# Kernel tuning notes

Hardware: AMD Instinct MI355X
Metric: run time of the kernel (lower is better)

The kernel has to match this reference:

```python
import jax, jax.numpy as jnp
from jax import lax

D_MODEL = 1024
BATCH = 4
SEQ = 4096
DEPTH = 2
DEC_BATCH = 128
DEC_SEQ = 8
PAST_LEN = 16384

N_MIXERS = 2
N_ATTN_LAYERS = (DEPTH + 1) // 2
N_RET_LAYERS = DEPTH // 2
PLE_DIM = 256
ROPE_THETA = 10000.0
NORM_EPS = 1e-6
NEG_INF = -1e30
WINDOW = 128
ATTN_HEADS = 16
ATTN_KV_HEADS = 4
ATTN_HEAD_DIM = 64
ATTN_GROUP = ATTN_HEADS // ATTN_KV_HEADS
ATTN_Q_DIM = ATTN_HEADS * ATTN_HEAD_DIM
ATTN_KV_DIM = ATTN_KV_HEADS * ATTN_HEAD_DIM
ATTN_IN_DIM = 2 * ATTN_Q_DIM + 2 * ATTN_KV_DIM
RET_HEADS = 4
RET_QK_DIM = D_MODEL // RET_HEADS
RET_V_DIM = 2 * RET_QK_DIM
RET_VW = RET_HEADS * RET_V_DIM
RET_IN_DIM = 2 * D_MODEL + 2 * RET_VW
RET_CHUNK = 128


def rms_norm(x, g):
    xf = x.astype(jnp.float32)
    y = xf * lax.rsqrt(jnp.mean(xf * xf, axis=-1, keepdims=True) + NORM_EPS)
    return (y * g.astype(jnp.float32)).astype(x.dtype)


def rope(x, pos):
    half = x.shape[-1] // 2
    inv = ROPE_THETA ** (-jnp.arange(half, dtype=jnp.float32) / half)
    ang = pos.astype(jnp.float32)[:, None] * inv[None, :]
    cos = jnp.cos(ang)[None, :, None, :]
    sin = jnp.sin(ang)[None, :, None, :]
    xf = x.astype(jnp.float32)
    x1, x2 = xf[..., :half], xf[..., half:]
    return jnp.concatenate([x1 * cos - x2 * sin, x2 * cos + x1 * sin], axis=-1).astype(x.dtype)


def sink_softmax(s, sink, mask):
    s = jnp.where(mask, s, NEG_INF)
    m = jnp.maximum(jnp.max(s, axis=-1, keepdims=True), sink)
    p = jnp.exp(s - m)
    return p / (jnp.sum(p, axis=-1, keepdims=True) + jnp.exp(sink - m))


def swa_project(h, w_in, pos):
    B, T, _ = h.shape
    z = h @ w_in
    q, k, v, g = jnp.split(z, [ATTN_Q_DIM, ATTN_Q_DIM + ATTN_KV_DIM, ATTN_Q_DIM + 2 * ATTN_KV_DIM], axis=-1)
    q = rope(q.reshape(B, T, ATTN_HEADS, ATTN_HEAD_DIM), pos)
    k = rope(k.reshape(B, T, ATTN_KV_HEADS, ATTN_HEAD_DIM), pos)
    v = v.reshape(B, T, ATTN_KV_HEADS, ATTN_HEAD_DIM)
    return q, k, v, g


def swa_prompt(h, w_in, sinks, w_out):
    B, T, _ = h.shape
    nb = T // WINDOW
    q, k, v, g = swa_project(h, w_in, jnp.arange(T))
    qb = q.reshape(B, nb, WINDOW, ATTN_KV_HEADS, ATTN_GROUP, ATTN_HEAD_DIM)
    kb = k.reshape(B, nb, WINDOW, ATTN_KV_HEADS, ATTN_HEAD_DIM)
    vb = v.reshape(B, nb, WINDOW, ATTN_KV_HEADS, ATTN_HEAD_DIM)
    kp = jnp.concatenate([jnp.zeros_like(kb[:, :1]), kb], axis=1)
    vp = jnp.concatenate([jnp.zeros_like(vb[:, :1]), vb], axis=1)
    k_band = jnp.concatenate([kp[:, :-1], kp[:, 1:]], axis=2)
    v_band = jnp.concatenate([vp[:, :-1], vp[:, 1:]], axis=2)
    s = jnp.einsum('bnqkgd,bnskd->bnkgqs', qb, k_band, preferred_element_type=jnp.float32) * (ATTN_HEAD_DIM ** -0.5)
    qi = jnp.arange(WINDOW)[:, None] + WINDOW
    kj = jnp.arange(2 * WINDOW)[None, :]
    diff = qi - kj
    band = (diff >= 0) & (diff < WINDOW)
    not_before_start = (jnp.arange(nb)[:, None, None] > 0) | (kj[None] >= WINDOW)
    mask = (band[None] & not_before_start)[None, :, None, None]
    sink = sinks.astype(jnp.float32).reshape(ATTN_KV_HEADS, ATTN_GROUP, 1, 1)
    p = sink_softmax(s, sink, mask).astype(v.dtype)
    o = jnp.einsum('bnkgqs,bnskd->bnqkgd', p, v_band).reshape(B, T, ATTN_Q_DIM)
    y = (o * jax.nn.silu(g)) @ w_out
    return y, k[:, T - WINDOW:], v[:, T - WINDOW:]


def swa_sample(h, k_buf, v_buf, w_in, sinks, w_out):
    B, L, _ = h.shape
    pos = PAST_LEN + jnp.arange(L)
    q, k, v, g = swa_project(h, w_in, pos)
    kc = jnp.concatenate([k_buf, k], axis=1)
    vc = jnp.concatenate([v_buf, v], axis=1)
    kpos = jnp.concatenate([PAST_LEN - WINDOW + jnp.arange(WINDOW), pos])
    diff = pos[:, None] - kpos[None, :]
    mask = ((diff >= 0) & (diff < WINDOW))[None, None, None]
    qg = q.reshape(B, L, ATTN_KV_HEADS, ATTN_GROUP, ATTN_HEAD_DIM)
    s = jnp.einsum('bqkgd,bskd->bkgqs', qg, kc, preferred_element_type=jnp.float32) * (ATTN_HEAD_DIM ** -0.5)
    sink = sinks.astype(jnp.float32).reshape(ATTN_KV_HEADS, ATTN_GROUP, 1, 1)
    p = sink_softmax(s, sink, mask).astype(vc.dtype)
    o = jnp.einsum('bkgqs,bskd->bqkgd', p, vc).reshape(B, L, ATTN_Q_DIM)
    y = (o * jax.nn.silu(g)) @ w_out
    return y, kc[:, -WINDOW:], vc[:, -WINDOW:]


def ret_log_gamma():
    return jnp.log1p(-(2.0 ** (-5.0 - jnp.arange(RET_HEADS, dtype=jnp.float32))))


def ret_project(h, w_in, pos):
    B, T, _ = h.shape
    z = h @ w_in
    q, k, v, g = jnp.split(z, [D_MODEL, 2 * D_MODEL, 2 * D_MODEL + RET_VW], axis=-1)
    q = rope(q.reshape(B, T, RET_HEADS, RET_QK_DIM), pos)
    k = rope(k.reshape(B, T, RET_HEADS, RET_QK_DIM), pos) * (RET_QK_DIM ** -0.5)
    v = v.reshape(B, T, RET_HEADS, RET_V_DIM)
    return q, k, v, g


def retention_chunk(state, q, k, v, lg):
    L = q.shape[1]
    q = q.astype(jnp.float32)
    k = k.astype(jnp.float32)
    v = v.astype(jnp.float32)
    idx = jnp.arange(L, dtype=jnp.float32)
    diff = idx[:, None] - idx[None, :]
    dmask = jnp.where(diff[None] >= 0, jnp.exp(jnp.maximum(diff, 0.0)[None] * lg[:, None, None]), 0.0)
    a = jnp.einsum('bqhd,bshd->bhqs', q, k) * dmask[None]
    inner = jnp.einsum('bhqs,bshe->bqhe', a, v)
    cross = jnp.einsum('bqhd,bhde->bqhe', q, state) * jnp.exp((idx + 1.0)[:, None] * lg[None])[None, :, :, None]
    k_dec = k * jnp.exp((L - 1.0 - idx)[:, None] * lg[None])[None, :, :, None]
    new_state = jnp.exp(L * lg)[None, :, None, None] * state + jnp.einsum('bshd,bshe->bhde', k_dec, v)
    return new_state, inner + cross


def ret_output(o, g, w_out, dtype):
    B, T = o.shape[0], o.shape[1]
    mu = jnp.mean(o, axis=-1, keepdims=True)
    var = jnp.mean(jnp.square(o - mu), axis=-1, keepdims=True)
    on = ((o - mu) * lax.rsqrt(var + NORM_EPS)).reshape(B, T, RET_VW).astype(dtype)
    return (on * jax.nn.silu(g)) @ w_out


def ret_prompt(h, w_in, w_out):
    B, T, _ = h.shape
    nc = T // RET_CHUNK
    q, k, v, g = ret_project(h, w_in, jnp.arange(T))
    lg = ret_log_gamma()
    to_chunks = lambda a: jnp.moveaxis(a.reshape(B, nc, RET_CHUNK, a.shape[2], a.shape[3]), 1, 0)

    def step(state, qkv):
        qc, kc, vc = qkv
        return retention_chunk(state, qc, kc, vc, lg)

    state0 = jnp.zeros((B, RET_HEADS, RET_QK_DIM, RET_V_DIM), jnp.float32)
    state, o = lax.scan(step, state0, (to_chunks(q), to_chunks(k), to_chunks(v)))
    o = jnp.moveaxis(o, 0, 1).reshape(B, T, RET_HEADS, RET_V_DIM)
    return ret_output(o, g, w_out, h.dtype), state


def ret_sample(h, state, w_in, w_out):
    L = h.shape[1]
    q, k, v, g = ret_project(h, w_in, PAST_LEN + jnp.arange(L))
    new_state, o = retention_chunk(state.astype(jnp.float32), q, k, v, ret_log_gamma())
    return ret_output(o, g, w_out, h.dtype), new_state.astype(state.dtype)


def residual_update(x, y, p, g_post, w_ple, w_gate):
    x = x + rms_norm(y, g_post)
    return x + jax.nn.sigmoid(x @ w_gate) * (p @ w_ple)


def setup_inputs(seed: int = 0) -> dict:
    key = jax.random.key(seed)
    ks = jax.random.split(key, 18)
    f32 = jnp.float32
    nrm = lambda k, shape, scale: jax.random.normal(k, shape, f32) * scale
    return {
        'x_prompt': nrm(ks[0], (BATCH, SEQ, D_MODEL), 1.0),
        'x_sample': nrm(ks[1], (DEC_BATCH, DEC_SEQ, D_MODEL), 1.0),
        'cache_k_win': nrm(ks[2], (N_ATTN_LAYERS, DEC_BATCH, WINDOW, ATTN_KV_HEADS, ATTN_HEAD_DIM), 1.0),
        'cache_v_win': nrm(ks[3], (N_ATTN_LAYERS, DEC_BATCH, WINDOW, ATTN_KV_HEADS, ATTN_HEAD_DIM), 1.0),
        'state_ret': nrm(ks[4], (N_RET_LAYERS, DEC_BATCH, RET_HEADS, RET_QK_DIM, RET_V_DIM), 0.1),
        'p_prompt': nrm(ks[5], (DEPTH, BATCH, SEQ, PLE_DIM), 1.0),
        'p_sample': nrm(ks[6], (DEPTH, DEC_BATCH, DEC_SEQ, PLE_DIM), 1.0),
        'pre_norm': 1.0 + nrm(ks[7], (DEPTH, D_MODEL), 0.1),
        'post_norm': 1.0 + nrm(ks[8], (DEPTH, D_MODEL), 0.1),
        'w_in_attn': nrm(ks[9], (N_ATTN_LAYERS, D_MODEL, ATTN_IN_DIM), D_MODEL ** -0.5),
        'attn_sinks': nrm(ks[10], (N_ATTN_LAYERS, ATTN_HEADS), 0.5),
        'w_out_attn': nrm(ks[11], (N_ATTN_LAYERS, ATTN_Q_DIM, D_MODEL), ATTN_Q_DIM ** -0.5),
        'w_in_ret': nrm(ks[12], (N_RET_LAYERS, D_MODEL, RET_IN_DIM), D_MODEL ** -0.5),
        'w_out_ret': nrm(ks[13], (N_RET_LAYERS, RET_VW, D_MODEL), RET_VW ** -0.5),
        'w_ple': nrm(ks[14], (DEPTH, PLE_DIM, D_MODEL), PLE_DIM ** -0.5),
        'w_ple_gate': nrm(ks[15], (DEPTH, D_MODEL, D_MODEL), D_MODEL ** -0.5),
    }


def reference(x_prompt, x_sample, cache_k_win, cache_v_win, state_ret, p_prompt, p_sample,
              pre_norm, post_norm, w_in_attn, attn_sinks, w_out_attn, w_in_ret, w_out_ret,
              w_ple, w_ple_gate):
    xp, xs = x_prompt, x_sample
    kwp, vwp, kws, vws, srp, srs = [], [], [], [], [], []
    for i in range(DEPTH):
        j = i // N_MIXERS
        hp = rms_norm(xp, pre_norm[i])
        hs = rms_norm(xs, pre_norm[i])
        if i % N_MIXERS == 0:
            yp, kp, vp = swa_prompt(hp, w_in_attn[j], attn_sinks[j], w_out_attn[j])
            ys, kn, vn = swa_sample(hs, cache_k_win[j], cache_v_win[j], w_in_attn[j], attn_sinks[j], w_out_attn[j])
            kwp.append(kp); vwp.append(vp); kws.append(kn); vws.append(vn)
        else:
            yp, sp = ret_prompt(hp, w_in_ret[j], w_out_ret[j])
            ys, sn = ret_sample(hs, state_ret[j], w_in_ret[j], w_out_ret[j])
            srp.append(sp.astype(state_ret.dtype)); srs.append(sn)
        xp = residual_update(xp, yp, p_prompt[i], post_norm[i], w_ple[i], w_ple_gate[i])
        xs = residual_update(xs, ys, p_sample[i], post_norm[i], w_ple[i], w_ple_gate[i])
    k_win_prompt = jnp.stack(kwp)
    v_win_prompt = jnp.stack(vwp)
    k_win_sample = jnp.stack(kws)
    v_win_sample = jnp.stack(vws)
    ret_state_prompt = jnp.stack(srp)
    ret_state_sample = jnp.stack(srs)
    return (xp, xs, k_win_prompt, v_win_prompt, k_win_sample, v_win_sample, ret_state_prompt, ret_state_sample)
```

## Files before the change

kernel.hip:

```cpp
#include <hip/hip_runtime.h>
#include <hip/hip_cooperative_groups.h>
#include <cstdio>
#include <cstdint>
namespace cg = cooperative_groups;

#define LAS __attribute__((address_space(3)))
typedef unsigned short bf16_t;
typedef short bf16x8 __attribute__((ext_vector_type(8)));
typedef float f32x4 __attribute__((ext_vector_type(4)));
typedef float f32x2 __attribute__((ext_vector_type(2)));
typedef unsigned u32x2 __attribute__((ext_vector_type(2)));
typedef unsigned u32x4 __attribute__((ext_vector_type(4)));

constexpr int MP = 16384, MS = 1024, MT = MP + MS;
constexpr int NT = 512;
#define REP_P0 1
#define REP_GIN 1
#define REP_ATT 1
#define REP_RA 1
#define REP_SYNC 0
#define REP_R3 1
#define REP_SCAN 1
#define REP_ROW 1
#define REP_GN1 1
// ... 105 lines not shown
            const unsigned og = xb_add(&bar[XB_TOP], 1u);
            const unsigned tg = og / nx;
            if (og + 1u == (tg + 1u) * nx) xb_add(&bar[XB_TOPGEN], 1u);
            else XB_SPIN(xb_ld(&bar[XB_TOPGEN]) == tg, bar);
            __builtin_amdgcn_fence(__ATOMIC_ACQUIRE, "agent");
            xb_add(&bar[XB_XGEN(b.x)], 1u);
            asm volatile("s_waitcnt vmcnt(0)" ::: "memory");
        } else {
            XB_SPIN(xb_ld(&bar[XB_XGEN(b.x)]) == gen, bar);
            __builtin_amdgcn_fence(__ATOMIC_ACQUIRE, "agent");
            asm volatile("s_waitcnt vmcnt(0)" ::: "memory");
        }
    }
    __syncthreads();
}

namespace pg8 {
constexpr int BM = 256, BK = 64, HALF = 128, HTB = HALF * BK * 2, STAGE_BYTES = 8 * HTB, NXCD = 8, WGM = 8;
__host__ __device__ __forceinline__ int lds_byte(int r, int c) { const int st = (r >> 4) * 2 + (c >> 5), rr = r & 15, cc = c & 31, ob = rr * 64 + cc * 2; return st * 1024 + (ob ^ (((ob >> 9) & 1) << 5)); }
__host__ __device__ __forceinline__ void stage_rc(int b, int& R, int& C) { const int st = b / 1024, sb = b % 1024, swz = sb ^ (((sb >> 9) & 1) << 5); R = (st >> 1) * 16 + swz / 64; C = (st & 1) * 32 + (swz % 64) / 2; }
struct Unit { int pm, pn; };
struct Gemm { const bf16_t* A; const bf16_t* Bt; int M, N, K; };
struct StaticOrder {
    int nM, nN, nwg, G, c;
    __host__ __device__ void init(int M, int N, int G_, int c_) { nM = M / BM; nN = N / BM; nwg = nM * nN; G = G_; c = c_; }
    __host__ __device__ bool next(int i, Unit& u) const {
        const long L = (long)i * G + c; if (L >= nwg) return false;
        int wgid = (int)L; { const int q = nwg / NXCD, r = nwg % NXCD, xcd = wgid % NXCD, off = wgid / NXCD; wgid = (xcd < r ? xcd * (q + 1) : r * (q + 1) + (xcd - r) * q) + off; }
        const int nig = WGM * nN, gid = wgid / nig, fm = gid * WGM, gsz = (nM - fm) < WGM ? (nM - fm) : WGM;
        u.pm = fm + ((wgid % nig) % gsz); u.pn = (wgid % nig) / gsz; return true;
    }
};

template <class Epi>
__device__ __forceinline__ void gemm_phase(LAS unsigned char* lds, const Gemm g, const StaticOrder& S, const Epi& E) {
    const int tid = otid(), wid = __builtin_amdgcn_readfirstlane(tid >> 6), lane = tid & 63, wr = wid >> 2, wc = wid & 3, fr = lane & 15, fq = lane >> 4;
    const int K = g.K, nt = K / BK;
    unsigned voffA[2], voffB[2];
#pragma unroll
    for (int i = 0; i < 2; ++i) { int R, C; stage_rc(tid * 16 + i * 8192, R, C); voffA[i] = (unsigned)(R * K + C) * 2u; voffB[i] = voffA[i]; }
    const size_t kstep = (size_t)(BK * 2);
    const size_t hstep = (size_t)HALF * K * 2;
    const size_t tstep = 2 * hstep;
    const unsigned ldsw = (unsigned)wid * 1024u;
    const int aoff = lds_byte(wr * 64 + fr, fq * 8), boff = lds_byte(wc * 32 + fr, fq * 8);
#define PG8_SA(b, h) (((b) * 2 + (h)) * HTB)
#define PG8_SB(b, h) ((4 + (b) * 2 + (h)) * HTB)
#define PG8_STAGE(bufoff, gbase, voff) do { _Pragma("unroll") for (int _i = 0; _i < 2; ++_i) \
        __builtin_amdgcn_global_load_lds((const unsigned*)((const char*)(gbase) + (voff)[_i]), (LAS unsigned*)(lds + (bufoff) + ldsw + _i * 8192), 16, 0, 0); } while (0)
#define PG8_LDA(dst, b, h) do { _Pragma("unroll") for (int m = 0; m < 4; ++m) _Pragma("unroll") for (int k = 0; k < 2; ++k) dst[m][k] = *(const LAS bf16x8*)(lds + PG8_SA(b, h) + aoff + m * 2048 + k * 1024); } while (0)
#define PG8_LDB(dst, b, h) do { _Pragma("unroll") for (int n = 0; n < 2; ++n) _Pragma("unroll") for (int k = 0; k < 2; ++k) dst[n][k] = *(const LAS bf16x8*)(lds + PG8_SB(b, h) + boff + n * 2048 + k * 1024); } while (0)
#define PG8_MMA(ai, bj, At, Bt) do { __builtin_amdgcn_s_setprio(1); _Pragma("unroll") for (int m = 0; m < 4; ++m) _Pragma("unroll") for (int n = 0; n < 2; ++n) _Pragma("unroll") for (int k = 0; k < 2; ++k) \
        acc[ai][bj][m][n] = __builtin_amdgcn_mfma_f32_16x16x32_bf16(Bt[n][k], At[m][k], acc[ai][bj][m][n], 0, 0, 0); __builtin_amdgcn_s_setprio(0); } while (0)
#define PG8_WAIT_V(n) asm volatile("s_waitcnt vmcnt(" #n ")" ::: "memory")
#define PG8_WAIT_L(n) asm volatile("s_waitcnt lgkmcnt(" #n ")" ::: "memory")
#define PG8_BAR __builtin_amdgcn_s_barrier()
#define PG8_SCHED __builtin_amdgcn_sched_barrier(0)
#define PG8_PTRS(u, pa, pb) do { const char* _a = (const char*)g.A + (size_t)(u).pm * tstep; const char* _b = (const char*)g.Bt + (size_t)(u).pn * tstep; if (Epi::swap(u)) { pa = _b; pb = _a; } else { pa = _a; pb = _b; } } while (0)
    Unit cur, nxt; int ui = 0;
    if (!S.next(0, cur)) return;
    f32x4 acc[2][2][4][2];
#pragma unroll
    for (int a = 0; a < 2; ++a)
#pragma unroll
        for (int b = 0; b < 2; ++b)
#pragma unroll
            for (int m = 0; m < 4; ++m)
#pragma unroll
// ... 512 lines not shown
    const int tid = otid(), w = tid >> 6, lane = tid & 63, l16 = lane & 15, g = lane >> 4;
    for (int it = blockIdx.x; it < 512; it += G) {
        const int c = it & 31, h = (it >> 5) & 3, b = it >> 7;
        const float lg = ret_lg(h);
        const size_t tok0 = (size_t)b * 4096 + c * 128;
        __syncthreads();
#pragma unroll
        for (int i = 0; i < 8; ++i) { const int ch = tid + 512 * i, s = ch >> 5, c8 = (ch & 31) * 8; const size_t src = (tok0 + s) * 1024 + h * 256 + c8;
            *(LAS u32x4*)(Qs + s * 264 + c8) = *(const u32x4*)(Zq + src); *(LAS u32x4*)(Ks + s * 264 + c8) = *(const u32x4*)(Zk + src); }
        __syncthreads();
        const int i_row = 16 * w + l16;
#pragma unroll
        for (int nt = 0; nt < 8; ++nt) {
            f32x4 a = {0.f, 0.f, 0.f, 0.f};
            if (nt <= w) {
#pragma unroll
                for (int ks = 0; ks < 8; ++ks) { const bf16x8 kf = *(const LAS bf16x8*)(Ks + (16 * nt + l16) * 264 + ks * 32 + g * 8), qf = *(const LAS bf16x8*)(Qs + i_row * 264 + ks * 32 + g * 8);
                    a = __builtin_amdgcn_mfma_f32_16x16x32_bf16(kf, qf, a, 0, 0, 0); }
#pragma unroll
                for (int r = 0; r < 4; ++r) { const int s = 16 * nt + 4 * g + r; a[r] = (s <= i_row) ? a[r] * __expf((float)(i_row - s) * lg) : 0.f; }
            }
            *(u32x2*)(ABUF + ((size_t)it * 128 + i_row) * 128 + 16 * nt + 4 * g) = pk4(a);
        }
        { const int d = tid & 255, sg0 = tid >> 8;
#pragma unroll
          for (int k = 0; k < 8; ++k) { const int s0 = 8 * (sg0 + 2 * k); float v[8];
#pragma unroll
              for (int jj = 0; jj < 8; ++jj) v[jj] = bf2f(Ks[(s0 + jj) * 264 + d]) * __expf((float)(127 - s0 - jj) * lg);
              u32x4 wv; wv.x = cvt_pk_bf16(v[0], v[1]); wv.y = cvt_pk_bf16(v[2], v[3]); wv.z = cvt_pk_bf16(v[4], v[5]); wv.w = cvt_pk_bf16(v[6], v[7]);
              *(u32x4*)(KDT + ((size_t)it * 256 + d) * 128 + s0) = wv; } }
    }
}

__device__ __forceinline__ void ret_scan_unit(LAS unsigned char* lds, int u, const bf16_t* __restrict__ vTp, const bf16_t* __restrict__ KDT, bf16_t* __restrict__ SC, float* __restrict__ out) {
    LAS bf16_t* VT = (LAS bf16_t*)lds;
    LAS bf16_t* ST = (LAS bf16_t*)(lds + 2 * 64 * 136 * 2);
    const int tid = otid(), w = tid >> 6, lane = tid & 63, l16 = lane & 15, g = lane >> 4;
    const int xcd = u & 7, jj = u >> 3, bh = xcd * 2 + (jj >> 3), es = jj & 7, h = bh & 3;
    const float lg = ret_lg(h), g128 = __expf(128.f * lg);
    __syncthreads();
    const bf16_t* vrow = vTp + ((size_t)bh * 512 + es * 64 + (tid >> 3)) * 4096 + (tid & 7) * 16;
    LAS bf16_t* vdst = VT + (tid >> 3) * 136 + (tid & 7) * 16;
    { const u32x4 a = *(const u32x4*)vrow, bq = *(const u32x4*)(vrow + 8); *(LAS u32x4*)vdst = a; *(LAS u32x4*)(vdst + 8) = bq; }
    f32x4 sacc[2][4];
#pragma unroll
    for (int dt = 0; dt < 2; ++dt)
#pragma unroll
        for (int et = 0; et < 4; ++et) sacc[dt][et] = (f32x4){0.f, 0.f, 0.f, 0.f};
    const bf16_t* kptr = KDT + ((size_t)bh * 32 * 256 + 32 * w + l16) * 128 + 8 * g;
    bf16_t* scp = SC + (((size_t)bh * 32) * 512 + es * 64 + (tid >> 5)) * 256 + (tid & 31) * 8;
    bf16x8 kf[2][4], kn[2][4];
#pragma unroll
    for (int dt = 0; dt < 2; ++dt)
#pragma unroll
        for (int ks = 0; ks < 4; ++ks) { kf[dt][ks] = *(const bf16x8*)(kptr + dt * 2048 + 32 * ks); kn[dt][ks] = kf[dt][ks]; }
    __syncthreads();
    for (int c = 0; c < 32; ++c) {
        const int buf = c & 1;
        u32x4 nv0 = {0u, 0u, 0u, 0u}, nv1 = {0u, 0u, 0u, 0u};
        if (c < 31) { nv0 = *(const u32x4*)(vrow + (c + 1) * 128); nv1 = *(const u32x4*)(vrow + (c + 1) * 128 + 8);
#pragma unroll
            for (int dt = 0; dt < 2; ++dt)
#pragma unroll
                for (int ks = 0; ks < 4; ++ks) kn[dt][ks] = *(const bf16x8*)(kptr + (size_t)(c + 1) * 256 * 128 + dt * 2048 + 32 * ks); }
        if (c > 0) {
#pragma unroll
            for (int k = 0; k < 4; ++k) { const u32x4 sv = *(const LAS u32x4*)(ST + (((c - 1) & 1) * 64 + (tid >> 5) + 16 * k) * 264 + (tid & 31) * 8);
                *(u32x4*)(scp + (size_t)c * 512 * 256 + (size_t)(16 * k) * 256) = sv; } }
        asm volatile("" ::: "memory");
        const LAS bf16_t* VTb = VT + buf * 64 * 136;
#pragma unroll
        for (int dt = 0; dt < 2; ++dt)
#pragma unroll
            for (int et = 0; et < 4; ++et) sacc[dt][et] *= g128;
#pragma unroll
        for (int et = 0; et < 4; ++et)
#pragma unroll
            for (int ks = 0; ks < 4; ++ks) { const bf16x8 vf = *(const LAS bf16x8*)(VTb + (16 * et + l16) * 136 + 32 * ks + 8 * g);
#pragma unroll
                for (int dt = 0; dt < 2; ++dt) sacc[dt][et] = __builtin_amdgcn_mfma_f32_16x16x32_bf16(kf[dt][ks], vf, sacc[dt][et], 0, 0, 0); }
        if (c < 31) {
#pragma unroll
            for (int dt = 0; dt < 2; ++dt)
#pragma unroll
                for (int et = 0; et < 4; ++et) *(LAS u32x2*)(ST + (buf * 64 + 16 * et + l16) * 264 + 32 * w + 16 * dt + 4 * g) = pk4(sacc[dt][et]);
            LAS bf16_t* d2 = vdst + (buf ^ 1) * 64 * 136; *(LAS u32x4*)d2 = nv0; *(LAS u32x4*)(d2 + 8) = nv1;
        }
        lds_barrier();
#pragma unroll
        for (int dt = 0; dt < 2; ++dt)
#pragma unroll
            for (int ks = 0; ks < 4; ++ks) kf[dt][ks] = kn[dt][ks];
    }
#pragma unroll
    for (int dt = 0; dt < 2; ++dt)
#pragma unroll
        for (int et = 0; et < 4; ++et)
#pragma unroll
            for (int r = 0; r < 4; ++r) out[OFF_RSP + ((size_t)bh * 256 + 32 * w + 16 * dt + 4 * g + r) * 512 + es * 64 + 16 * et + l16] = sacc[dt][et][r];
}

__device__ __forceinline__ void ret_out_items(LAS unsigned char* lds, const bf16_t* __restrict__ Zq, const bf16_t* __restrict__ vTp, const bf16_t* __restrict__ ABUF, const bf16_t* __restrict__ SC, bf16_t* __restrict__ ORET, int G) {
    LAS bf16_t* VS = (LAS bf16_t*)lds;
    LAS bf16_t* SS = (LAS bf16_t*)(lds + 2 * 64 * 136 * 2);
    for (int it = blockIdx.x; it < 512; it += G) {
        const int tid = otid(), w = tid >> 6, lane = tid & 63, l16 = lane & 15, g = lane >> 4;
        const int bh = it >> 5, c = it & 31, b = bh >> 2, h = bh & 3;
        const float lg = ret_lg(h), gi = __expf((float)(16 * w + l16 + 1) * lg);
        bf16x8 af[4], qf[8];
        { const bf16_t* aptr = ABUF + (((size_t)bh * 32 + c) * 128 + 16 * w + l16) * 128 + 8 * g;
          const bf16_t* qptr = Zq + ((size_t)b * 4096 + c * 128 + 16 * w + l16) * 1024 + h * 256 + 8 * g;
#pragma unroll
          for (int ks = 0; ks < 4; ++ks) af[ks] = *(const bf16x8*)(aptr + 32 * ks);
#pragma unroll
          for (int kd = 0; kd < 8; ++kd) qf[kd] = *(const bf16x8*)(qptr + 32 * kd); }
        const bf16_t* vsrc = vTp + ((size_t)bh * 512 + (tid >> 4)) * 4096 + c * 128 + (tid & 15) * 8;
        const bf16_t* ssrc = SC + (((size_t)bh * 32 + c) * 512 + (tid >> 5)) * 256 + (tid & 31) * 8;
        LAS bf16_t* vd = VS + (tid >> 4) * 136 + (tid & 15) * 8; LAS bf16_t* sd = SS + (tid >> 5) * 264 + (tid & 31) * 8;
        LAS bf16_t* OW = (LAS bf16_t*)(lds + 2 * 64 * 136 * 2 + 2 * 64 * 264 * 2) + w * (16 * 72);
        bf16_t* optr = ORET + ((size_t)b * 4096 + c * 128 + 16 * w + (lane >> 3)) * 2048 + h * 512 + (lane & 7) * 8;
        u32x4 rv[2], rs[4];
#pragma unroll
        for (int j = 0; j < 2; ++j) rv[j] = *(const u32x4*)(vsrc + (size_t)(32 * j) * 4096);
#pragma unroll
        for (int j = 0; j < 4; ++j) rs[j] = *(const u32x4*)(ssrc + (size_t)(16 * j) * 256);
        __syncthreads();
#pragma unroll
        for (int j = 0; j < 2; ++j) *(LAS u32x4*)(vd + 32 * j * 136) = rv[j];
#pragma unroll
        for (int j = 0; j < 4; ++j) *(LAS u32x4*)(sd + 16 * j * 264) = rs[j];
        __syncthreads();
        for (int es = 0; es < 8; ++es) {
            const int buf = es & 1;
            if (es < 7) {
#pragma unroll
                for (int j = 0; j < 2; ++j) rv[j] = *(const u32x4*)(vsrc + (size_t)((es + 1) * 64 + 32 * j) * 4096);
#pragma unroll
                for (int j = 0; j < 4; ++j) rs[j] = *(const u32x4*)(ssrc + (size_t)((es + 1) * 64 + 16 * j) * 256);
            }
            asm volatile("" ::: "memory");
            const LAS bf16_t* VSb = VS + buf * 64 * 136; const LAS bf16_t* SSb = SS + buf * 64 * 264;
#pragma unroll
            for (int et = 0; et < 4; ++et) {
                f32x4 oin = {0.f, 0.f, 0.f, 0.f}, ocr = {0.f, 0.f, 0.f, 0.f};
#pragma unroll
                for (int ks = 0; ks < 4; ++ks) { const bf16x8 vf = *(const LAS bf16x8*)(VSb + (16 * et + l16) * 136 + 32 * ks + 8 * g); oin = __builtin_amdgcn_mfma_f32_16x16x32_bf16(vf, af[ks], oin, 0, 0, 0); }
                if (c > 0) {
#pragma unroll
                    for (int kd = 0; kd < 8; ++kd) { const bf16x8 sf = *(const LAS bf16x8*)(SSb + (16 * et + l16) * 264 + 32 * kd + 8 * g); ocr = __builtin_amdgcn_mfma_f32_16x16x32_bf16(sf, qf[kd], ocr, 0, 0, 0); }
                }
                *(LAS u32x2*)(OW + l16 * 72 + 16 * et + 4 * g) = pk4(oin + ocr * gi);
            }
            asm volatile("s_waitcnt lgkmcnt(0)" ::: "memory");
#pragma unroll
            for (int k = 0; k < 2; ++k) { const u32x4 ov = *(const LAS u32x4*)(OW + ((lane >> 3) + 8 * k) * 72 + (lane & 7) * 8); *(u32x4*)(optr + (size_t)(8 * k) * 2048 + es * 64) = ov; }
            asm volatile("" ::: "memory");
            if (es < 7) {
#pragma unroll
                for (int j = 0; j < 2; ++j) *(LAS u32x4*)(vd + ((buf ^ 1) * 64 + 32 * j) * 136) = rv[j];
#pragma unroll
                for (int j = 0; j < 4; ++j) *(LAS u32x4*)(sd + ((buf ^ 1) * 64 + 16 * j) * 264) = rs[j];
            }
            lds_barrier();
        }
    }
}

__device__ __forceinline__ void ret_sample(LAS unsigned char* lds, const Params& P, const bf16_t* __restrict__ Zq, const bf16_t* __restrict__ Zk, const bf16_t* __restrict__ vTs, bf16_t* __restrict__ ORET, unsigned* ctr, unsigned* done, unsigned target) {
    LAS float* qs = (LAS float*)lds;
    LAS float* kds = qs + 2048;
    LAS float* A8 = kds + 2048;
    LAS float* red = A8 + 64;
    volatile LAS int* slot = (volatile LAS int*)(lds + LDS_BYTES - 32);
    for (;;) {
        const int tid = otid();
        __syncthreads();
        if (tid == 0) *slot = (done && xb_ld(done) >= target) ? 512 : (int)atomicAdd(ctr, 1u);
        __syncthreads();
        const int it = *slot;
        if (it >= 512) break;
        const int bs = it >> 2, h = it & 3;
        const float lg = ret_lg(h), g8 = __expf(8.f * lg), ig8 = __expf(-8.f * lg);
#pragma unroll
        for (int k = 0; k < 4; ++k) { const int e = tid + 512 * k, i = e >> 8, d = e & 255; const size_t src = (size_t)(MP + bs * 8 + i) * 1024 + h * 256 + d;
            qs[d * 8 + i] = bf2f(Zq[src]) * __expf((float)(i + 1) * lg); kds[d * 8 + i] = bf2f(Zk[src]) * __expf((float)(7 - i) * lg); }
        __syncthreads();
        if (tid < 64) { const int i = tid >> 3, s = tid & 7; float a = 0.f;
            if (s <= i) { for (int d = 0; d < 256; ++d) a += qs[d * 8 + i] * kds[d * 8 + s]; a *= ig8; }
            A8[tid] = a; }
        const int eg = tid & 127, dp = tid >> 7, e0 = 4 * eg;
        f32x4 vq[8];
#pragma unroll
        for (int jj = 0; jj < 4; ++jj) { const u32x4 wv = *(const u32x4*)(vTs + ((size_t)((bs * 4 + h) * 512 + e0 + jj)) * 8);
            vq[0][jj] = bflo(wv.x); vq[1][jj] = bfhi(wv.x); vq[2][jj] = bflo(wv.y); vq[3][jj] = bfhi(wv.y); vq[4][jj] = bflo(wv.z); vq[5][jj] = bfhi(wv.z); vq[6][jj] = bflo(wv.w); vq[7][jj] = bfhi(wv.w); }
        f32x4 cr[8];
#pragma unroll
        for (int i = 0; i < 8; ++i) cr[i] = (f32x4){0.f, 0.f, 0.f, 0.f};
        const size_t sbase = ((size_t)(bs * 4 + h) * 256 + dp * 64) * 512 + e0;
// ... 96 lines not shown
        if (t < 3584) { TILE_DESC(t, Wc, Wtc, Kc, Nc, pc, tlc); TILE_LOAD(Wc, Nc, pc, tlc, r); }
        for (; t < 3584; t += G) {
            __syncthreads();
#pragma unroll
            for (int i = 0; i < 8; ++i) T[(kq + 8 * i) * 65 + nn] = r[i];
            __syncthreads();
            const int ntn = Nc >> 6, n0 = (tlc % ntn) * 64, k0 = (tlc / ntn) * 64; bf16_t* Wto = Wtc; const int Ko = Kc;
            if (t + G < 3584) { TILE_DESC(t + G, Wc, Wtc, Kc, Nc, pc, tlc); TILE_LOAD(Wc, Nc, pc, tlc, r); }
#pragma unroll
            for (int i = 0; i < 4; ++i) { const int n2 = nq + 16 * i; *(unsigned*)(Wto + (size_t)(n0 + n2) * Ko + k0 + kk2) = cvt_pk_bf16(T[kk2 * 65 + n2], T[(kk2 + 1) * 65 + n2]); }
        }
        __syncthreads();
#undef TILE_DESC
#undef TILE_LOAD
    }
    for (int e = blockIdx.x * NT + tid; e < 4104 * 160; e += G * NT) {
        const int pi = e / 160, f = e % 160; const int pos = pi < 4096 ? pi : 16384 + (pi - 4096);
        if (f < 32) { const float inv = powf(10000.f, -(float)f / 32.f), ang = (float)pos * inv; TABA[((size_t)pi * 32 + f) * 2] = cosf(ang); TABA[((size_t)pi * 32 + f) * 2 + 1] = sinf(ang); }
        else { const int f2 = f - 32; const float inv = powf(10000.f, -(float)f2 / 128.f), ang = (float)pos * inv; TABR[((size_t)pi * 128 + f2) * 2] = cosf(ang); TABR[((size_t)pi * 128 + f2) * 2 + 1] = sinf(ang); }
    }
    for (int e = blockIdx.x * NT + tid; e < 2 * MT * 64; e += G * NT) {
        const int i = e / (MT * 64), rem = e % (MT * 64), row = rem >> 6, c4 = (rem & 63) * 4;
        const float* src = row < MP ? P.p_prompt + ((size_t)i * MP + row) * 256 + c4 : P.p_sample + ((size_t)i * MS + row - MP) * 256 + c4;
        *(u32x2*)(PB + ((size_t)i * MT + row) * 256 + c4) = pk4(*(const f32x4*)src);
    }
    rms_rows(P.x_prompt, P.x_sample, P.pre_norm, H, G);
}
    if (P.ws == nullptr) grid.sync();
    GSYNC();

for (int rep_ = 0; rep_ < REP_GIN; ++rep_) {
    { pg8::Gemm g{H, WT_IN_ATTN, MT, 2560, 1024}; SO.init(MT, 2560, G, blockIdx.x);
      EpiInAttn E{ZQ, ZK, ZG, VTP, VTS, TABA, P.out}; pg8::gemm_phase(lds, g, SO, E); }
    { pg8::Gemm g{PB, WT_PLE, MP, 1024, 256}; SO.init(MP, 1024, G, blockIdx.x);
      EpiB16 E{PLE, 1024}; pg8::gemm_phase(lds, g, SO, E);
      skinny_gemm(lds, PB + (size_t)MP * 256, WT_PLE, 256, SkB16{PLE + (size_t)MP * 1024}, G); }
}
    GSYNC();

for (int rep_ = 0; rep_ < REP_ATT; ++rep_) {
    attn_prompt(lds, ZQ, ZK, ZG, VTP, P.sinks, OG, G);
    attn_sample(lds, P, ZQ, ZK, ZG, VTS, OG, G);
}
    GSYNC();

for (int rep_ = 0; rep_ < REP_GN1; ++rep_) {
    { pg8::Gemm g{OG, WT_OUT_ATTN, MP, 1024, 1024}; SO.init(MP, 1024, G, blockIdx.x); EpiB16 E{Y, 1024}; pg8::gemm_phase(lds, g, SO, E);
      skinny_gemm(lds, OG + (size_t)MP * 1024, WT_OUT_ATTN, 1024, SkB16{Y + (size_t)MP * 1024}, G); }
}
    GSYNC();
for (int rep_ = 0; rep_ < REP_ROW; ++rep_) {
    resid_rows<false>(P.x_prompt, P.x_sample, nullptr, Y, P.post_norm, H, G);
}
    GSYNC();
for (int rep_ = 0; rep_ < REP_GN1; ++rep_) {
    { pg8::Gemm g{H, WT_GATE, MP, 1024, 1024}; SO.init(MP, 1024, G, blockIdx.x); EpiGate<true> E{H, PLE, nullptr, X2}; pg8::gemm_phase(lds, g, SO, E);
      skinny_gemm(lds, H + (size_t)MP * 1024, WT_GATE, 1024, SkGate<true>{H + (size_t)MP * 1024, PLE + (size_t)MP * 1024, nullptr, X2 + (size_t)MP * 1024}, G); }
}
    GSYNC();
for (int rep_ = 0; rep_ < REP_ROW; ++rep_) {
    rms_rows_b16(X2, P.pre_norm + 1024, H, G);
}
    GSYNC();
for (int rep_ = 0; rep_ < REP_GIN; ++rep_) {
    { pg8::Gemm g{H, WT_IN_RET, MT, 6144, 1024}; SO.init(MT, 6144, G, blockIdx.x);
      EpiInRet E{ZQ, ZK, ZG, VTP, VTS, TABR}; pg8::gemm_phase(lds, g, SO, E); }
    { pg8::Gemm g{PB + (size_t)MT * 256, WT_PLE + 1024 * 256, MP, 1024, 256}; SO.init(MP, 1024, G, blockIdx.x);
      EpiB16 E{PLE, 1024}; pg8::gemm_phase(lds, g, SO, E);
      skinny_gemm(lds, PB + (size_t)MT * 256 + (size_t)MP * 256, WT_PLE + 1024 * 256, 256, SkB16{PLE + (size_t)MP * 1024}, G); }
}
    GSYNC();
for (int rep_ = 0; rep_ < REP_RA; ++rep_) {
    ret_A(lds, ZQ, ZK, ABUF, KDT, G);
}
    GSYNC();
    { unsigned* ctr = (unsigned*)(ws + WS_BAR + 14336); unsigned* done = ctr + 64;
      const unsigned nscan = G < 128 ? (unsigned)G : 128u;
      if (blockIdx.x < 128) { for (int rep_ = 0; rep_ < REP_SCAN; ++rep_) for (int u = blockIdx.x; u < 128; u += G) ret_scan_unit(lds, u, VTP, KDT, SC, P.out); if (tid == 0) xb_add(done, 1u); }
      else ret_sample(lds, P, ZQ, ZK, VTS, ORET, ctr, done, nscan);
      GSYNC();
      for (int rep_ = 0; rep_ < REP_R3; ++rep_) ret_out_items(lds, ZQ, VTP, ABUF, SC, ORET, G);
      ret_sample(lds, P, ZQ, ZK, VTS, ORET, ctr, nullptr, 0u); }
for (int rep_ = 0; rep_ < REP_SYNC; ++rep_) GSYNC();
    GSYNC();
for (int rep_ = 0; rep_ < REP_ROW; ++rep_) {
    ret_gnorm(ORET, ZG, OG, G);
}
    GSYNC();
for (int rep_ = 0; rep_ < REP_GN1; ++rep_) {
    { pg8::Gemm g{OG, WT_OUT_RET, MP, 1024, 2048}; SO.init(MP, 1024, G, blockIdx.x); EpiB16 E{Y, 1024}; pg8::gemm_phase(lds, g, SO, E);
      skinny_gemm(lds, OG + (size_t)MP * 2048, WT_OUT_RET, 2048, SkB16{Y + (size_t)MP * 1024}, G); }
}
    GSYNC();
for (int rep_ = 0; rep_ < REP_ROW; ++rep_) {
    resid_rows<true>(nullptr, nullptr, X2, Y, P.post_norm + 1024, H, G);
}
    GSYNC();
for (int rep_ = 0; rep_ < REP_GN1; ++rep_) {
    { pg8::Gemm g{H, WT_GATE + 1024 * 1024, MP, 1024, 1024}; SO.init(MP, 1024, G, blockIdx.x); EpiGate<false> E{H, PLE, P.out, nullptr}; pg8::gemm_phase(lds, g, SO, E);
      skinny_gemm(lds, H + (size_t)MP * 1024, WT_GATE + 1024 * 1024, 1024, SkGate<false>{H + (size_t)MP * 1024, PLE + (size_t)MP * 1024, P.out + (size_t)MP * 1024, nullptr}, G); }
}
}

extern "C" void kernel_launch(void* const* d_in, const int* in_sizes, int n_in, void* d_out, int out_size, void* d_ws, size_t ws_size, hipStream_t stream) {
    static int grid_blocks = 0;
    if (!grid_blocks) {
        int dev = 0, cus = 0, per_cu = 0;
        hipGetDevice(&dev);
        hipDeviceGetAttribute(&cus, hipDeviceAttributeMultiprocessorCount, dev);
        hipFuncSetAttribute((const void*)hybrid_fwd, hipFuncAttributeMaxDynamicSharedMemorySize, LDS_BYTES);
        hipOccupancyMaxActiveBlocksPerMultiprocessor(&per_cu, (const void*)hybrid_fwd, NT, LDS_BYTES);
        if (per_cu < 1) per_cu = 1;
        if (per_cu > 1) per_cu = 1;
        grid_blocks = cus * per_cu;
// ... 13 lines not shown
```

Before: 1.213 ms.

## Fuse retention scan with output computation and use tail scheduling for PLE GEMMs

The retention chunk scan now produces the intra-chunk and cross-chunk outputs inline, using the running state kept in LDS. This removes the separate ret_out_items pass, the SC state spill to global memory and one grid sync. The trade-off is that only 128 blocks do the fused sequential work while the other blocks run the sample path. In addition, when the grid has 256 blocks, the PLE GEMMs use a TailOrder schedule that hands their tiles only to blocks left idle after the larger input GEMM's tail wave.

```diff
diff --git a/kernel.hip b/kernel.hip
--- a/kernel.hip
+++ b/kernel.hip
@@ -161,8 +161,14 @@
     }
 };
 
-template <class Epi>
-__device__ __forceinline__ void gemm_phase(LAS unsigned char* lds, const Gemm g, const StaticOrder& S, const Epi& E) {
+struct TailOrder {
+    int first, nblk, nwg, c;
+    __host__ __device__ void init(int M, int first_, int G_, int c_) { nwg = (M / BM) * 4; first = first_; nblk = G_ - first_; c = c_; }
+    __host__ __device__ bool next(int i, Unit& u) const { if (c < first) return false; const int L = (c - first) + i * nblk; if (L >= nwg) return false; u.pm = L >> 2; u.pn = L & 3; return true; }
+};
+
+template <class Epi, class Sched>
+__device__ __forceinline__ void gemm_phase(LAS unsigned char* lds, const Gemm g, const Sched& S, const Epi& E) {
     const int tid = otid(), wid = __builtin_amdgcn_readfirstlane(tid >> 6), lane = tid & 63, wr = wid >> 2, wc = wid & 3, fr = lane & 15, fq = lane >> 4;
     const int K = g.K, nt = K / BK;
     unsigned voffA[2], voffB[2];
@@ -741,13 +747,15 @@
     }
 }
 
-__device__ __forceinline__ void ret_scan_unit(LAS unsigned char* lds, int u, const bf16_t* __restrict__ vTp, const bf16_t* __restrict__ KDT, bf16_t* __restrict__ SC, float* __restrict__ out) {
-    LAS bf16_t* VT = (LAS bf16_t*)lds;
-    LAS bf16_t* ST = (LAS bf16_t*)(lds + 2 * 64 * 136 * 2);
+__device__ __forceinline__ void ret_seq_unit(LAS unsigned char* lds, int u, const bf16_t* __restrict__ Zq, const bf16_t* __restrict__ vTp, const bf16_t* __restrict__ ABUF, const bf16_t* __restrict__ KDT,
+                                             bf16_t* __restrict__ ORET, float* __restrict__ out) {
+    LAS bf16_t* ST = (LAS bf16_t*)lds;
+    LAS bf16_t* VT = (LAS bf16_t*)(lds + 2 * 64 * 264 * 2);
     const int tid = otid(), w = tid >> 6, lane = tid & 63, l16 = lane & 15, g = lane >> 4;
-    const int xcd = u & 7, jj = u >> 3, bh = xcd * 2 + (jj >> 3), es = jj & 7, h = bh & 3;
-    const float lg = ret_lg(h), g128 = __expf(128.f * lg);
+    const int xcd = u & 7, jj = u >> 3, bh = xcd * 2 + (jj >> 3), es = jj & 7, b = bh >> 2, h = bh & 3;
+    const float lg = ret_lg(h), g128 = __expf(128.f * lg), gi = __expf((float)(16 * w + l16 + 1) * lg);
     __syncthreads();
+    for (int e = tid; e < 64 * 264 / 2; e += NT) ((LAS unsigned*)ST)[e] = 0u;
     const bf16_t* vrow = vTp + ((size_t)bh * 512 + es * 64 + (tid >> 3)) * 4096 + (tid & 7) * 16;
     LAS bf16_t* vdst = VT + (tid >> 3) * 136 + (tid & 7) * 16;
     { const u32x4 a = *(const u32x4*)vrow, bq = *(const u32x4*)(vrow + 8); *(LAS u32x4*)vdst = a; *(LAS u32x4*)(vdst + 8) = bq; }
@@ -756,28 +764,40 @@
     for (int dt = 0; dt < 2; ++dt)
 #pragma unroll
         for (int et = 0; et < 4; ++et) sacc[dt][et] = (f32x4){0.f, 0.f, 0.f, 0.f};
+    const bf16_t* aptr = ABUF + ((size_t)bh * 32 * 128 + 16 * w + l16) * 128 + 8 * g;
+    const bf16_t* qptr = Zq + ((size_t)b * 4096 + 16 * w + l16) * 1024 + h * 256 + 8 * g;
     const bf16_t* kptr = KDT + ((size_t)bh * 32 * 256 + 32 * w + l16) * 128 + 8 * g;
-    bf16_t* scp = SC + (((size_t)bh * 32) * 512 + es * 64 + (tid >> 5)) * 256 + (tid & 31) * 8;
-    bf16x8 kf[2][4], kn[2][4];
-#pragma unroll
-    for (int dt = 0; dt < 2; ++dt)
-#pragma unroll
-        for (int ks = 0; ks < 4; ++ks) { kf[dt][ks] = *(const bf16x8*)(kptr + dt * 2048 + 32 * ks); kn[dt][ks] = kf[dt][ks]; }
+    bf16_t* optr = ORET + ((size_t)b * 4096 + 16 * w + l16) * 2048 + h * 512 + es * 64 + 4 * g;
+    bf16x8 af[4], qf[8], kf[2][4];
+#pragma unroll
+    for (int ks = 0; ks < 4; ++ks) af[ks] = *(const bf16x8*)(aptr + 32 * ks);
+#pragma unroll
+    for (int kd = 0; kd < 8; ++kd) qf[kd] = *(const bf16x8*)(qptr + 32 * kd);
     __syncthreads();
     for (int c = 0; c < 32; ++c) {
         const int buf = c & 1;
+#pragma unroll
+        for (int dt = 0; dt < 2; ++dt)
+#pragma unroll
+            for (int ks = 0; ks < 4; ++ks) kf[dt][ks] = *(const bf16x8*)(kptr + (size_t)c * 256 * 128 + dt * 2048 + 32 * ks);
         u32x4 nv0 = {0u, 0u, 0u, 0u}, nv1 = {0u, 0u, 0u, 0u};
-        if (c < 31) { nv0 = *(const u32x4*)(vrow + (c + 1) * 128); nv1 = *(const u32x4*)(vrow + (c + 1) * 128 + 8);
-#pragma unroll
-            for (int dt = 0; dt < 2; ++dt)
-#pragma unroll
-                for (int ks = 0; ks < 4; ++ks) kn[dt][ks] = *(const bf16x8*)(kptr + (size_t)(c + 1) * 256 * 128 + dt * 2048 + 32 * ks); }
-        if (c > 0) {
-#pragma unroll
-            for (int k = 0; k < 4; ++k) { const u32x4 sv = *(const LAS u32x4*)(ST + (((c - 1) & 1) * 64 + (tid >> 5) + 16 * k) * 264 + (tid & 31) * 8);
-                *(u32x4*)(scp + (size_t)c * 512 * 256 + (size_t)(16 * k) * 256) = sv; } }
-        asm volatile("" ::: "memory");
-        const LAS bf16_t* VTb = VT + buf * 64 * 136;
+        if (c < 31) { nv0 = *(const u32x4*)(vrow + (c + 1) * 128); nv1 = *(const u32x4*)(vrow + (c + 1) * 128 + 8); }
+        const LAS bf16_t* VTb = VT + buf * 64 * 136; const LAS bf16_t* STb = ST + buf * 64 * 264;
+#pragma unroll
+        for (int et = 0; et < 4; ++et) {
+            f32x4 oin = {0.f, 0.f, 0.f, 0.f}, ocr = {0.f, 0.f, 0.f, 0.f};
+#pragma unroll
+            for (int ks = 0; ks < 4; ++ks) { const bf16x8 vf = *(const LAS bf16x8*)(VTb + (16 * et + l16) * 136 + 32 * ks + 8 * g); oin = __builtin_amdgcn_mfma_f32_16x16x32_bf16(vf, af[ks], oin, 0, 0, 0); }
+#pragma unroll
+            for (int kd = 0; kd < 8; ++kd) { const bf16x8 sf = *(const LAS bf16x8*)(STb + (16 * et + l16) * 264 + 32 * kd + 8 * g); ocr = __builtin_amdgcn_mfma_f32_16x16x32_bf16(sf, qf[kd], ocr, 0, 0, 0); }
+            *(u32x2*)(optr + (size_t)c * 128 * 2048 + 16 * et) = pk4(oin + ocr * gi);
+        }
+        if (c < 31) {
+#pragma unroll
+            for (int ks = 0; ks < 4; ++ks) af[ks] = *(const bf16x8*)(aptr + (size_t)(c + 1) * 128 * 128 + 32 * ks);
+#pragma unroll
+            for (int kd = 0; kd < 8; ++kd) qf[kd] = *(const bf16x8*)(qptr + (size_t)(c + 1) * 128 * 1024 + 32 * kd);
+        }
 #pragma unroll
         for (int dt = 0; dt < 2; ++dt)
 #pragma unroll
@@ -788,18 +808,12 @@
             for (int ks = 0; ks < 4; ++ks) { const bf16x8 vf = *(const LAS bf16x8*)(VTb + (16 * et + l16) * 136 + 32 * ks + 8 * g);
 #pragma unroll
                 for (int dt = 0; dt < 2; ++dt) sacc[dt][et] = __builtin_amdgcn_mfma_f32_16x16x32_bf16(kf[dt][ks], vf, sacc[dt][et], 0, 0, 0); }
-        if (c < 31) {
-#pragma unroll
-            for (int dt = 0; dt < 2; ++dt)
-#pragma unroll
-                for (int et = 0; et < 4; ++et) *(LAS u32x2*)(ST + (buf * 64 + 16 * et + l16) * 264 + 32 * w + 16 * dt + 4 * g) = pk4(sacc[dt][et]);
-            LAS bf16_t* d2 = vdst + (buf ^ 1) * 64 * 136; *(LAS u32x4*)d2 = nv0; *(LAS u32x4*)(d2 + 8) = nv1;
-        }
-        lds_barrier();
 #pragma unroll
         for (int dt = 0; dt < 2; ++dt)
 #pragma unroll
-            for (int ks = 0; ks < 4; ++ks) kf[dt][ks] = kn[dt][ks];
+            for (int et = 0; et < 4; ++et) *(LAS u32x2*)(ST + ((buf ^ 1) * 64 + 16 * et + l16) * 264 + 32 * w + 16 * dt + 4 * g) = pk4(sacc[dt][et]);
+        if (c < 31) { LAS bf16_t* d2 = vdst + (buf ^ 1) * 64 * 136; *(LAS u32x4*)d2 = nv0; *(LAS u32x4*)(d2 + 8) = nv1; }
+        __syncthreads();
     }
 #pragma unroll
     for (int dt = 0; dt < 2; ++dt)
@@ -807,72 +821,6 @@
         for (int et = 0; et < 4; ++et)
 #pragma unroll
             for (int r = 0; r < 4; ++r) out[OFF_RSP + ((size_t)bh * 256 + 32 * w + 16 * dt + 4 * g + r) * 512 + es * 64 + 16 * et + l16] = sacc[dt][et][r];
-}
-
-__device__ __forceinline__ void ret_out_items(LAS unsigned char* lds, const bf16_t* __restrict__ Zq, const bf16_t* __restrict__ vTp, const bf16_t* __restrict__ ABUF, const bf16_t* __restrict__ SC, bf16_t* __restrict__ ORET, int G) {
-    LAS bf16_t* VS = (LAS bf16_t*)lds;
-    LAS bf16_t* SS = (LAS bf16_t*)(lds + 2 * 64 * 136 * 2);
-    for (int it = blockIdx.x; it < 512; it += G) {
-        const int tid = otid(), w = tid >> 6, lane = tid & 63, l16 = lane & 15, g = lane >> 4;
-        const int bh = it >> 5, c = it & 31, b = bh >> 2, h = bh & 3;
-        const float lg = ret_lg(h), gi = __expf((float)(16 * w + l16 + 1) * lg);
-        bf16x8 af[4], qf[8];
-        { const bf16_t* aptr = ABUF + (((size_t)bh * 32 + c) * 128 + 16 * w + l16) * 128 + 8 * g;
-          const bf16_t* qptr = Zq + ((size_t)b * 4096 + c * 128 + 16 * w + l16) * 1024 + h * 256 + 8 * g;
-#pragma unroll
-          for (int ks = 0; ks < 4; ++ks) af[ks] = *(const bf16x8*)(aptr + 32 * ks);
-#pragma unroll
-          for (int kd = 0; kd < 8; ++kd) qf[kd] = *(const bf16x8*)(qptr + 32 * kd); }
-        const bf16_t* vsrc = vTp + ((size_t)bh * 512 + (tid >> 4)) * 4096 + c * 128 + (tid & 15) * 8;
-        const bf16_t* ssrc = SC + (((size_t)bh * 32 + c) * 512 + (tid >> 5)) * 256 + (tid & 31) * 8;
-        LAS bf16_t* vd = VS + (tid >> 4) * 136 + (tid & 15) * 8; LAS bf16_t* sd = SS + (tid >> 5) * 264 + (tid & 31) * 8;
-        LAS bf16_t* OW = (LAS bf16_t*)(lds + 2 * 64 * 136 * 2 + 2 * 64 * 264 * 2) + w * (16 * 72);
-        bf16_t* optr = ORET + ((size_t)b * 4096 + c * 128 + 16 * w + (lane >> 3)) * 2048 + h * 512 + (lane & 7) * 8;
-        u32x4 rv[2], rs[4];
-#pragma unroll
-        for (int j = 0; j < 2; ++j) rv[j] = *(const u32x4*)(vsrc + (size_t)(32 * j) * 4096);
-#pragma unroll
-        for (int j = 0; j < 4; ++j) rs[j] = *(const u32x4*)(ssrc + (size_t)(16 * j) * 256);
-        __syncthreads();
-#pragma unroll
-        for (int j = 0; j < 2; ++j) *(LAS u32x4*)(vd + 32 * j * 136) = rv[j];
-#pragma unroll
-        for (int j = 0; j < 4; ++j) *(LAS u32x4*)(sd + 16 * j * 264) = rs[j];
-        __syncthreads();
-        for (int es = 0; es < 8; ++es) {
-            const int buf = es & 1;
-            if (es < 7) {
-#pragma unroll
-                for (int j = 0; j < 2; ++j) rv[j] = *(const u32x4*)(vsrc + (size_t)((es + 1) * 64 + 32 * j) * 4096);
-#pragma unroll
-                for (int j = 0; j < 4; ++j) rs[j] = *(const u32x4*)(ssrc + (size_t)((es + 1) * 64 + 16 * j) * 256);
-            }
-            asm volatile("" ::: "memory");
-            const LAS bf16_t* VSb = VS + buf * 64 * 136; const LAS bf16_t* SSb = SS + buf * 64 * 264;
-#pragma unroll
-            for (int et = 0; et < 4; ++et) {
-                f32x4 oin = {0.f, 0.f, 0.f, 0.f}, ocr = {0.f, 0.f, 0.f, 0.f};
-#pragma unroll
-                for (int ks = 0; ks < 4; ++ks) { const bf16x8 vf = *(const LAS bf16x8*)(VSb + (16 * et + l16) * 136 + 32 * ks + 8 * g); oin = __builtin_amdgcn_mfma_f32_16x16x32_bf16(vf, af[ks], oin, 0, 0, 0); }
-                if (c > 0) {
-#pragma unroll
-                    for (int kd = 0; kd < 8; ++kd) { const bf16x8 sf = *(const LAS bf16x8*)(SSb + (16 * et + l16) * 264 + 32 * kd + 8 * g); ocr = __builtin_amdgcn_mfma_f32_16x16x32_bf16(sf, qf[kd], ocr, 0, 0, 0); }
-                }
-                *(LAS u32x2*)(OW + l16 * 72 + 16 * et + 4 * g) = pk4(oin + ocr * gi);
-            }
-            asm volatile("s_waitcnt lgkmcnt(0)" ::: "memory");
-#pragma unroll
-            for (int k = 0; k < 2; ++k) { const u32x4 ov = *(const LAS u32x4*)(OW + ((lane >> 3) + 8 * k) * 72 + (lane & 7) * 8); *(u32x4*)(optr + (size_t)(8 * k) * 2048 + es * 64) = ov; }
-            asm volatile("" ::: "memory");
-            if (es < 7) {
-#pragma unroll
-                for (int j = 0; j < 2; ++j) *(LAS u32x4*)(vd + ((buf ^ 1) * 64 + 32 * j) * 136) = rv[j];
-#pragma unroll
-                for (int j = 0; j < 4; ++j) *(LAS u32x4*)(sd + ((buf ^ 1) * 64 + 16 * j) * 264) = rs[j];
-            }
-            lds_barrier();
-        }
-    }
 }
 
 __device__ __forceinline__ void ret_sample(LAS unsigned char* lds, const Params& P, const bf16_t* __restrict__ Zq, const bf16_t* __restrict__ Zk, const bf16_t* __restrict__ vTs, bf16_t* __restrict__ ORET, unsigned* ctr, unsigned* done, unsigned target) {
@@ -1035,8 +983,9 @@
 for (int rep_ = 0; rep_ < REP_GIN; ++rep_) {
     { pg8::Gemm g{H, WT_IN_ATTN, MT, 2560, 1024}; SO.init(MT, 2560, G, blockIdx.x);
       EpiInAttn E{ZQ, ZK, ZG, VTP, VTS, TABA, P.out}; pg8::gemm_phase(lds, g, SO, E); }
-    { pg8::Gemm g{PB, WT_PLE, MP, 1024, 256}; SO.init(MP, 1024, G, blockIdx.x);
-      EpiB16 E{PLE, 1024}; pg8::gemm_phase(lds, g, SO, E);
+    { pg8::Gemm g{PB, WT_PLE, MP, 1024, 256}; EpiB16 E{PLE, 1024};
+      if (G == 256) { pg8::TailOrder TO; TO.init(MP, 680 - 512, G, blockIdx.x); pg8::gemm_phase(lds, g, TO, E); }
+      else { SO.init(MP, 1024, G, blockIdx.x); pg8::gemm_phase(lds, g, SO, E); }
       skinny_gemm(lds, PB + (size_t)MP * 256, WT_PLE, 256, SkB16{PLE + (size_t)MP * 1024}, G); }
 }
     GSYNC();
@@ -1068,8 +1017,9 @@
 for (int rep_ = 0; rep_ < REP_GIN; ++rep_) {
     { pg8::Gemm g{H, WT_IN_RET, MT, 6144, 1024}; SO.init(MT, 6144, G, blockIdx.x);
       EpiInRet E{ZQ, ZK, ZG, VTP, VTS, TABR}; pg8::gemm_phase(lds, g, SO, E); }
-    { pg8::Gemm g{PB + (size_t)MT * 256, WT_PLE + 1024 * 256, MP, 1024, 256}; SO.init(MP, 1024, G, blockIdx.x);
-      EpiB16 E{PLE, 1024}; pg8::gemm_phase(lds, g, SO, E);
+    { pg8::Gemm g{PB + (size_t)MT * 256, WT_PLE + 1024 * 256, MP, 1024, 256}; EpiB16 E{PLE, 1024};
+      if (G == 256) { pg8::TailOrder TO; TO.init(MP, 1632 - 6 * 256, G, blockIdx.x); pg8::gemm_phase(lds, g, TO, E); }
+      else { SO.init(MP, 1024, G, blockIdx.x); pg8::gemm_phase(lds, g, SO, E); }
       skinny_gemm(lds, PB + (size_t)MT * 256 + (size_t)MP * 256, WT_PLE + 1024 * 256, 256, SkB16{PLE + (size_t)MP * 1024}, G); }
 }
     GSYNC();
@@ -1077,12 +1027,8 @@
     ret_A(lds, ZQ, ZK, ABUF, KDT, G);
 }
     GSYNC();
-    { unsigned* ctr = (unsigned*)(ws + WS_BAR + 14336); unsigned* done = ctr + 64;
-      const unsigned nscan = G < 128 ? (unsigned)G : 128u;
-      if (blockIdx.x < 128) { for (int rep_ = 0; rep_ < REP_SCAN; ++rep_) for (int u = blockIdx.x; u < 128; u += G) ret_scan_unit(lds, u, VTP, KDT, SC, P.out); if (tid == 0) xb_add(done, 1u); }
-      else ret_sample(lds, P, ZQ, ZK, VTS, ORET, ctr, done, nscan);
-      GSYNC();
-      for (int rep_ = 0; rep_ < REP_R3; ++rep_) ret_out_items(lds, ZQ, VTP, ABUF, SC, ORET, G);
+    { unsigned* ctr = (unsigned*)(ws + WS_BAR + 14336);
+      if (blockIdx.x < 128) for (int u = blockIdx.x; u < 128; u += G) ret_seq_unit(lds, u, ZQ, VTP, ABUF, KDT, ORET, P.out);
       ret_sample(lds, P, ZQ, ZK, VTS, ORET, ctr, nullptr, 0u); }
 for (int rep_ = 0; rep_ < REP_SYNC; ++rep_) GSYNC();
     GSYNC();
```

After: 1.185 ms. 1.02x faster.
